# Optimization experiments

Hardware: AMD Instinct MI355X
Metric: run time of the kernel (lower is better)

The kernel has to match this reference:

```python
import jax
import jax.numpy as jnp
from jax import lax


D_MODEL = 1024
BATCH = 4
SEQ = 8192
DEPTH = 4

HEAD_DIM = 64
A_HEADS = 4
A_WIDTH = A_HEADS * HEAD_DIM
DILATED_PATTERNS = ((128, 1), (512, 4), (2048, 16))
ALIBI_MAX_EXP = 8.0
B_HEADS = 6
B_Q_RANK = 256
B_KV_RANK = 128
B_NOPE = 64
B_ROPE = 32
B_V = 64
B_QK = B_NOPE + B_ROPE
B_WIDTH = B_HEADS * B_V
C_HEADS = 6
C_KV_HEADS = 2
C_WIDTH = C_HEADS * HEAD_DIM
C_KV_WIDTH = C_KV_HEADS * HEAD_DIM
MIX_WIDTH = A_WIDTH + B_WIDTH + C_WIDTH

GRID_W = 64
ROPE_THETA = 10000.0
Q_BLOCK = 128
NORM_EPS = 1e-6
MASK_VALUE = -1e30

IN_SPLITS = (A_WIDTH, A_WIDTH, A_WIDTH, A_WIDTH,
             B_Q_RANK, B_KV_RANK, B_ROPE, B_WIDTH,
             C_WIDTH, C_KV_WIDTH, C_KV_WIDTH, C_WIDTH)
IN_COLS = sum(IN_SPLITS)


def rms_norm(x, g):
    x32 = x.astype(jnp.float32)
    y = x32 * lax.rsqrt(jnp.mean(x32 * x32, axis=-1, keepdims=True) + NORM_EPS)
    return (y * g.astype(jnp.float32)).astype(x.dtype)


def rope(x, pos):
    dr = x.shape[-1]
    half = dr // 2
    freqs = ROPE_THETA ** (-2.0 * jnp.arange(half, dtype=jnp.float32) / dr)
    ang = pos.astype(jnp.float32)[:, None] * freqs[None, :]
    cos = jnp.cos(ang)[:, None, :]
    sin = jnp.sin(ang)[:, None, :]
    x1 = x[..., :half].astype(jnp.float32)
    x2 = x[..., half:].astype(jnp.float32)
    return jnp.concatenate([x1 * cos - x2 * sin, x2 * cos + x1 * sin], axis=-1).astype(x.dtype)


def split_cols(proj):
    parts = []
    off = 0
    for w in IN_SPLITS:
        parts.append(proj[..., off:off + w])
        off += w
    return parts


def dense_attention(q, k, v):
    B, S, Hq, dk = q.shape
    Hkv = k.shape[2]
    G = Hq // Hkv
    dv = v.shape[-1]
    nblk = S // Q_BLOCK
    scale = dk ** -0.5
    qb = q.reshape(B, nblk, Q_BLOCK, Hkv, G, dk).transpose(1, 0, 2, 3, 4, 5)

    def one_block(qblk):
        s = jnp.einsum('bqkgd,bskd->bkgqs', qblk, k, preferred_element_type=jnp.float32) * scale
        p = jax.nn.softmax(s, axis=-1).astype(v.dtype)
        return jnp.einsum('bkgqs,bskd->bqkgd', p, v)

    out = lax.map(one_block, qb)
    return out.transpose(1, 0, 2, 3, 4, 5).reshape(B, S, Hq * dv)


def dilated_attention(q, k, v, slopes):
    B, S, H, hd = q.shape
    scale = hd ** -0.5
    outs = []
    lses = []
    for window, dil in DILATED_PATTERNS:
        half = window // (2 * dil)
        L = S // dil
        nb = -(-L // half)
        pad = nb * half - L

        def by_residue(a):
            return a.reshape(B, L, dil, H, hd)

        qd = jnp.pad(by_residue(q), ((0, 0), (0, pad), (0, 0), (0, 0), (0, 0)))
        qd = qd.reshape(B, nb, half, dil, H, hd)
        kp = jnp.pad(by_residue(k), ((0, 0), (half, pad + half), (0, 0), (0, 0), (0, 0)))
        vp = jnp.pad(by_residue(v), ((0, 0), (half, pad + half), (0, 0), (0, 0), (0, 0)))
        kp = kp.reshape(B, nb + 2, half, dil, H, hd)
        vp = vp.reshape(B, nb + 2, half, dil, H, hd)
        kw = jnp.concatenate([kp[:, :-2], kp[:, 1:-1], kp[:, 2:]], axis=2)
        vw = jnp.concatenate([vp[:, :-2], vp[:, 1:-1], vp[:, 2:]], axis=2)

        s = jnp.einsum('bnidhe,bnjdhe->bndhij', qd, kw, preferred_element_type=jnp.float32) * scale
        qi = jnp.arange(half)
        kj = jnp.arange(3 * half) - half
        delta = kj[None, :] - qi[:, None]
        key_pos = jnp.arange(nb)[:, None] * half + kj[None, :]
        valid = (jnp.abs(delta) <= half)[None] & ((key_pos >= 0) & (key_pos < L))[:, None, :]
        dist = (jnp.abs(delta) * dil).astype(jnp.float32)
        bias = -slopes[:, None, None] * dist[None]
        s = s + bias[None, None, None]
        s = jnp.where(valid[None, :, None, None], s, MASK_VALUE)
        m = jnp.max(s, axis=-1, keepdims=True)
        p = jnp.exp(s - m)
        den = jnp.sum(p, axis=-1, keepdims=True)
        o = jnp.einsum('bndhij,bnjdhe->bnidhe', (p / den).astype(v.dtype), vw)
        lse = (m + jnp.log(den))[..., 0]
        o = o.reshape(B, nb * half, dil, H, hd)[:, :L].reshape(B, S, H, hd)
        lse = lse.transpose(0, 1, 4, 2, 3).reshape(B, nb * half, dil, H)[:, :L].reshape(B, S, H)
        outs.append(o.astype(jnp.float32))
        lses.append(lse)
    w = jax.nn.softmax(jnp.stack(lses, axis=0), axis=0)
    out = jnp.sum(w[..., None] * jnp.stack(outs, axis=0), axis=0)
    return out.astype(q.dtype)


def setup_inputs(seed: int = 0) -> dict:
    key = jax.random.key(seed)
    ks = jax.random.split(key, 16)

    def nrm(k, shape, scale):
        return jax.random.normal(k, shape, jnp.float32) * scale

    def gain(k, shape):
        return 1.0 + 0.02 * jax.random.normal(k, shape, jnp.float32)

    return {
        'x': jax.random.normal(ks[0], (BATCH, SEQ, D_MODEL), jnp.float32),
        'norm_g': gain(ks[1], (DEPTH, D_MODEL)),
        'w_in': nrm(ks[2], (DEPTH, D_MODEL, IN_COLS), D_MODEL ** -0.5),
        'a_q_norm_g': gain(ks[3], (DEPTH, HEAD_DIM)),
        'a_k_norm_g': gain(ks[4], (DEPTH, HEAD_DIM)),
        'b_q_lat_norm_g': gain(ks[5], (DEPTH, B_Q_RANK)),
        'b_kv_lat_norm_g': gain(ks[6], (DEPTH, B_KV_RANK)),
        'w_b_q_up': nrm(ks[7], (DEPTH, B_Q_RANK, B_HEADS * B_QK), B_Q_RANK ** -0.5),
        'w_b_kv_up': nrm(ks[8], (DEPTH, B_KV_RANK, B_HEADS * (B_NOPE + B_V)), B_KV_RANK ** -0.5),
        'b_q_norm_g': gain(ks[9], (DEPTH, B_QK)),
        'b_k_norm_g': gain(ks[10], (DEPTH, B_QK)),
        'c_q_norm_g': gain(ks[11], (DEPTH, HEAD_DIM)),
        'c_k_norm_g': gain(ks[12], (DEPTH, HEAD_DIM)),
        'w_out': nrm(ks[13], (DEPTH, MIX_WIDTH, D_MODEL), MIX_WIDTH ** -0.5),
    }


def reference(x, norm_g, w_in, a_q_norm_g, a_k_norm_g, b_q_lat_norm_g, b_kv_lat_norm_g,
              w_b_q_up, w_b_kv_up, b_q_norm_g, b_k_norm_g, c_q_norm_g, c_k_norm_g, w_out):
    B, S, _ = x.shape
    t = jnp.arange(S)
    n_rows = S // GRID_W
    row = jnp.repeat(jnp.arange(n_rows), GRID_W)
    col = jnp.tile(jnp.arange(GRID_W), n_rows)
    slopes = 2.0 ** (-ALIBI_MAX_EXP * jnp.arange(1, A_HEADS + 1, dtype=jnp.float32) / A_HEADS)
    half_c = HEAD_DIM // 2

    for l in range(DEPTH):
        h = rms_norm(x, norm_g[l])
        proj = h @ w_in[l]
        (aq, ak, av, ag, bq_lat, bkv_lat, bk_pe, bg, cq, ck, cv, cg) = split_cols(proj)

        qa = rms_norm(aq.reshape(B, S, A_HEADS, HEAD_DIM), a_q_norm_g[l])
        ka = rms_norm(ak.reshape(B, S, A_HEADS, HEAD_DIM), a_k_norm_g[l])
        va = av.reshape(B, S, A_HEADS, HEAD_DIM)
        ya = dilated_attention(qa, ka, va, slopes).reshape(B, S, A_WIDTH) * jax.nn.silu(ag)

        qb = (rms_norm(bq_lat, b_q_lat_norm_g[l]) @ w_b_q_up[l]).reshape(B, S, B_HEADS, B_QK)
        kvb = (rms_norm(bkv_lat, b_kv_lat_norm_g[l]) @ w_b_kv_up[l]).reshape(B, S, B_HEADS, B_NOPE + B_V)
        k_nope = kvb[..., :B_NOPE]
        vb = kvb[..., B_NOPE:]
        k_pe = jnp.broadcast_to(bk_pe[:, :, None, :], (B, S, B_HEADS, B_ROPE))
        qb = rms_norm(qb, b_q_norm_g[l])
        kb = rms_norm(jnp.concatenate([k_nope, k_pe], axis=-1), b_k_norm_g[l])
        qb = jnp.concatenate([qb[..., :B_NOPE], rope(qb[..., B_NOPE:], t)], axis=-1)
        kb = jnp.concatenate([kb[..., :B_NOPE], rope(kb[..., B_NOPE:], t)], axis=-1)
        yb = dense_attention(qb, kb, vb) * jax.nn.silu(bg)

        qc = rms_norm(cq.reshape(B, S, C_HEADS, HEAD_DIM), c_q_norm_g[l])
        kc = rms_norm(ck.reshape(B, S, C_KV_HEADS, HEAD_DIM), c_k_norm_g[l])
        vc = cv.reshape(B, S, C_KV_HEADS, HEAD_DIM)
        qc = jnp.concatenate([rope(qc[..., :half_c], row), rope(qc[..., half_c:], col)], axis=-1)
        kc = jnp.concatenate([rope(kc[..., :half_c], row), rope(kc[..., half_c:], col)], axis=-1)
        yc = dense_attention(qc, kc, vc) * jax.nn.silu(cg)

        y = jnp.concatenate([ya, yb, yc], axis=-1)
        x = x + y @ w_out[l]
    return x
```

## Files before the change

### kernel.hip

```cpp
#include <hip/hip_runtime.h>
#include <hip/hip_cooperative_groups.h>
#include <stdint.h>
#include <cstdio>
namespace cg = cooperative_groups;

typedef __attribute__((ext_vector_type(8))) short bf16x8;
typedef __attribute__((ext_vector_type(4))) short s16x4;
typedef __attribute__((ext_vector_type(16))) float f32x16;
typedef __attribute__((ext_vector_type(2))) float f32x2;
typedef __attribute__((ext_vector_type(2))) __bf16 bf2;
typedef __attribute__((ext_vector_type(4))) unsigned u32x4;
typedef unsigned short u16;

#define DI __device__ __forceinline__
#define MFMA32(a, b, c) __builtin_amdgcn_mfma_f32_32x32x16_bf16((a), (b), (c), 0, 0, 0)

constexpr int S = 8192, T = 32768, DEPTH = 4;
constexpr int NIN = 2848, NINP = 2944;
constexpr float EPS = 1e-6f;
constexpr int NTH = 512, NWV = 8;
constexpr float LOG2E = 1.4426950408889634f;
constexpr float QSCALE64 = 0.125f * LOG2E;
constexpr float QSCALE96 = 0.10206207261596575f * LOG2E;
#ifndef NPHASE
// ... 274 lines not shown
  __syncthreads();
  stage(0, lds); stage(1, lds + STG);
  bf16x8 af0[2], wf0[4], af1[2], wf1[4];
  auto rd = [&](const char* buf, int s, bf16x8 (&af)[2], bf16x8 (&wf)[4]) {
#pragma unroll
    for (int a = 0; a < 2; ++a) af[a] = *(const bf16x8*)(buf + swz64(wm * 64 + a * 32 + r32, 2 * s + h));
#pragma unroll
    for (int b = 0; b < 4; ++b) wf[b] = *(const bf16x8*)(buf + 16384 + swz64(wn * 128 + b * 32 + r32, 2 * s + h));
  };
  auto mm = [&](const bf16x8 (&af)[2], const bf16x8 (&wf)[4]) {
#pragma unroll
    for (int a = 0; a < 2; ++a)
#pragma unroll
      for (int b = 0; b < 4; ++b) acc[a][b] = MFMA32(wf[b], af[a], acc[a][b]);
  };
  int cur = 0;
#pragma unroll 1
  for (int kt = 0; kt < nk; ++kt) {
    if (kt + 1 < nk) asm volatile("s_waitcnt vmcnt(4)" ::: "memory"); else asm volatile("s_waitcnt vmcnt(0)" ::: "memory");
    asm volatile("s_waitcnt lgkmcnt(0)" ::: "memory"); __builtin_amdgcn_s_barrier(); asm volatile("" ::: "memory");
    const char* buf = lds + cur * STG;
    { const int nx2 = cur == 0 ? 2 : cur - 1; if (kt + 2 < nk) stage(kt + 2, lds + nx2 * STG); }
    rd(buf, 0, af0, wf0);
    if (kt > 0) mm(af1, wf1);
    rd(buf, 1, af1, wf1);
    mm(af0, wf0);
#ifndef NO_SGB4
    __builtin_amdgcn_sched_group_barrier(0x100, 6, 0);
    __builtin_amdgcn_sched_group_barrier(0x008, 8, 0);
    __builtin_amdgcn_sched_group_barrier(0x100, 6, 0);
    __builtin_amdgcn_sched_group_barrier(0x008, 8, 0);
#endif
    cur = cur == 2 ? 0 : cur + 1;
  }
  mm(af1, wf1);
  asm volatile("s_waitcnt lgkmcnt(0)" ::: "memory"); __builtin_amdgcn_s_barrier(); asm volatile("" ::: "memory");
}

constexpr int WREG = 20480;
DI void stg4(char* wl, int rs, int trow, int colbyte, float a, float b, float c, float e) {
  *(uint2*)(wl + trow * rs + colbyte) = make_uint2(pk(a, b), pk(c, e));
}
template <int CH>
DI void flush_rows(const char* wl, int rs, int lane, char* dst0, size_t dstride) {
  asm volatile("" : "+v"(lane));
#pragma unroll
  for (int j = 0; j < CH; ++j) {
    const int idx = j * 64 + lane, row = idx / CH, ch = idx % CH;
    const uint4 t = *(const uint4*)(wl + row * rs + ch * 16);
    *(uint4*)(dst0 + (size_t)row * dstride + ch * 16) = t;
  }
}
DI void epi_gemm1(const Params& p, int l, const f32x16& a0, const f32x16& a1, int token, int trow, int cb, int h, char* wl) {
  constexpr int RS = 144;
  const int sp = token & 8191;
  const float rs = rsqrtf(p.sumsq_x[l * T + token] * (1.f / 1024.f) + EPS);
  float v[2][16];
#pragma unroll
  for (int i = 0; i < 16; ++i) { v[0][i] = a0[i] * rs; v[1][i] = a1[i] * rs; }
  if (cb < 512 || (cb >= 1792 && cb < 2304)) {
    float ss = 0.f;
#pragma unroll
    for (int i = 0; i < 16; ++i) ss += v[0][i] * v[0][i] + v[1][i] * v[1][i];
    ss = xsum32(ss);
    const float r = rsqrtf(ss * (1.f / 64.f) + EPS);
    const float* g; float qs = 1.f; bool rope = false;
    if (cb < 256)       { g = p.aq_g + l * 64; qs = QSCALE64; }
    else if (cb < 512)  { g = p.ak_g + l * 64; }
    else if (cb < 2176) { g = p.cq_g + l * 64; qs = QSCALE64; rope = true; }
    else                { g = p.ck_g + l * 64; rope = true; }
    const float rq = r * qs;
#pragma unroll
    for (int nb = 0; nb < 2; ++nb)
#pragma unroll
      for (int g4 = 0; g4 < 4; ++g4) {
        const float4 gg = *(const float4*)(g + nb * 32 + 8 * g4 + 4 * h);
        v[nb][4 * g4] *= rq * gg.x; v[nb][4 * g4 + 1] *= rq * gg.y; v[nb][4 * g4 + 2] *= rq * gg.z; v[nb][4 * g4 + 3] *= rq * gg.w;
      }
    if (rope) {
#pragma unroll
      for (int nb = 0; nb < 2; ++nb) {
        const int pos = nb == 0 ? (sp >> 6) : (sp & 63);
#pragma unroll
        for (int i = 0; i < 8; ++i) {
          const float2 cs = p.rope[pos * 16 + crow(i, h)];
          const float x1 = v[nb][i], x2 = v[nb][i + 8];
          v[nb][i] = x1 * cs.x - x2 * cs.y; v[nb][i + 8] = x2 * cs.x + x1 * cs.y;
        }
      }
    }
  } else if ((cb >= 512 && cb < 768) || (cb >= 2304 && cb < 2432)) {
  } else if (cb >= 1024 && cb < 1408) {
    float ss = 0.f;
#pragma unroll
    for (int i = 0; i < 16; ++i) ss += v[0][i] * v[0][i] + v[1][i] * v[1][i];
    ss = xsum32(ss);
    if (h == 0) atomicAdd((cb < 1280 ? p.ss_ql : p.ss_kvl) + l * T + token, ss);
  } else if (cb == 2816) {
    float ss = 0.f;
#pragma unroll
    for (int i = 0; i < 16; ++i) ss += v[0][i] * v[0][i];
    ss = xsum32(ss);
    if (h == 0) p.kpe_ss[token] = ss;
    const float* g = p.bk_g + l * 96 + 64;
#pragma unroll
    for (int i = 0; i < 8; ++i) {
      const int j = crow(i, h);
      const float2 cs = p.rope[sp * 16 + j];
      const float x1 = v[0][i] * g[j], x2 = v[0][i + 8] * g[16 + j];
      v[0][i] = x1 * cs.x - x2 * cs.y; v[0][i + 8] = x2 * cs.x + x1 * cs.y;
    }
#pragma unroll
    for (int g4 = 0; g4 < 4; ++g4)
      *(float4*)(wl + trow * RS + (8 * g4 + 4 * h) * 4) = make_float4(v[0][4 * g4], v[0][4 * g4 + 1], v[0][4 * g4 + 2], v[0][4 * g4 + 3]);
    return;
  } else {
#pragma unroll
    for (int nb = 0; nb < 2; ++nb)
#pragma unroll
      for (int i = 0; i < 16; ++i) { const float x = v[nb][i]; v[nb][i] = x / (1.f + __expf(-x)); }
  }
#pragma unroll
  for (int nb = 0; nb < 2; ++nb)
#pragma unroll
    for (int g4 = 0; g4 < 4; ++g4)
      stg4(wl, RS, trow, (nb * 32 + 8 * g4 + 4 * h) * 2, v[nb][4 * g4], v[nb][4 * g4 + 1], v[nb][4 * g4 + 2], v[nb][4 * g4 + 3]);
}

DI void gemm1_flush(const Params& p, int cb, int token0, const char* wl, int lane) {
  const int b = token0 >> 13, sp0 = token0 & 8191;
  char* dst; size_t dstride;
  if (cb < 256)       { dst = (char*)(p.Qa + ((size_t)(b * 4 + (cb >> 6)) * S + sp0) * 64); dstride = 128; }
  else if (cb < 512)  { dst = (char*)(p.Ka + ((size_t)(b * 4 + ((cb - 256) >> 6)) * S + sp0) * 64); dstride = 128; }
  else if (cb < 768)  { dst = (char*)(p.Va + ((size_t)(b * 4 + ((cb - 512) >> 6)) * S + sp0) * 64); dstride = 128; }
  else if (cb < 1024) { dst = (char*)(p.Gate + (size_t)token0 * 1024 + (cb - 768)); dstride = 2048; }
  else if (cb < 1280) { dst = (char*)(p.qlat + (size_t)token0 * 256 + (cb - 1024)); dstride = 512; }
  else if (cb < 1408) { dst = (char*)(p.kvlat + (size_t)token0 * 128 + (cb - 1280)); dstride = 256; }
  else if (cb < 1792) { dst = (char*)(p.Gate + (size_t)token0 * 1024 + 256 + (cb - 1408)); dstride = 2048; }
  else if (cb < 2176) { dst = (char*)(p.Qc + ((size_t)(b * 6 + ((cb - 1792) >> 6)) * S + sp0) * 64); dstride = 128; }
  else if (cb < 2304) { dst = (char*)(p.Kc + ((size_t)(b * 2 + ((cb - 2176) >> 6)) * S + sp0) * 64); dstride = 128; }
  else if (cb < 2432) { dst = (char*)(p.Vc + ((size_t)(b * 2 + ((cb - 2304) >> 6)) * S + sp0) * 64); dstride = 128; }
  else if (cb < 2816) { dst = (char*)(p.Gate + (size_t)token0 * 1024 + 640 + (cb - 2432)); dstride = 2048; }
  else                { dst = (char*)(p.R + (size_t)token0 * 32); dstride = 128; }
  flush_rows<8>(wl, 144, lane, dst, dstride);
}

DI void phase_gemm1(const KArgs& ka, int l, char* lds) {
  const Params p = make_params(ka);
  const int tid = otid(), wave = __builtin_amdgcn_readfirstlane(tid >> 6), lane = tid & 63, r32 = lane & 31, h = lane >> 5;
  const int wm = wave >> 1, wn = wave & 1;
  const u16* Wt = p.WinT + (size_t)l * NINP * 1024;
  char* wl = lds + wave * WREG;
  const int xcd = blockIdx.x & 7, jb = blockIdx.x >> 3, nbx = gridDim.x >> 3;
  const int nrnd = (192 - jb + nbx - 1) / nbx;
  for (int ir = 0; ir < nrnd; ++ir) {
    const int kr = (jb >= (nbx >> 1)) ? (ir == 0 ? nrnd - 1 : ir - 1) : ir;
    const int q = jb + kr * nbx;
    const int mt = xcd * 16 + (q & 15), nt = q >> 4;
    const int token0 = mt * 256 + wm * 64;
    if (nt < 11) {
      f32x16 acc[2][4];
      gemm_tile<4>(p.xg, 1024, Wt, 1024, mt * 256, nt * 256, lds, acc);
#pragma unroll
      for (int hf = 0; hf < 2; ++hf) {
        const int cb = nt * 256 + wn * 128 + hf * 64;
#pragma unroll
        for (int a = 0; a < 2; ++a) epi_gemm1(p, l, acc[a][2 * hf], acc[a][2 * hf + 1], token0 + a * 32 + r32, a * 32 + r32, cb, h, wl);
        gemm1_flush(p, cb, token0, wl, lane);
      }
    } else {
      f32x16 acc[2][2];
      gemm_tile<2>(p.xg, 1024, Wt, 1024, mt * 256, 2816, lds, acc);
      const int cb = 2816 + wn * 64;
      if (cb >= 2880) continue;
#pragma unroll
      for (int a = 0; a < 2; ++a) epi_gemm1(p, l, acc[a][0], acc[a][1], token0 + a * 32 + r32, a * 32 + r32, cb, h, wl);
      gemm1_flush(p, cb, token0, wl, lane);
    }
  }
}

DI void attn_a_block(const Params& p, int b, int head, int pat, int grp, char* lds) {
  const int tid = otid(), wave = __builtin_amdgcn_readfirstlane(tid >> 6), lane = tid & 63, r32 = lane & 31, h = lane >> 5;
  const int sh = 2 * pat, dil = 1 << sh, L = S >> sh, L32s = 8 - sh;
  const int wi0 = grp * 8, r = wi0 >> L32s, lb0 = (wi0 & ((1 << L32s) - 1)) * 32;
  const int l0 = lb0 + wave * 32, lbase = lb0 - 64;
  const size_t hb = (size_t)(b * 4 + head) * S;
  const u16* Qh = p.Qa + hb * 64; const u16* Kh = p.Ka + hb * 64; const u16* Vh = p.Va + hb * 64;
  char* Kimg = lds; char* Vimg = lds + 384 * 128;
#pragma unroll
  for (int q = 0; q < 6; ++q) {
    const int P = (wave * 6 + q) * 64 + lane, row = P >> 3, cp = P & 7;
    int lk = lbase + row; lk = lk < 0 ? 0 : (lk >= L ? L - 1 : lk);
    const size_t tok = (size_t)((lk << sh) + r) * 64;
    __builtin_amdgcn_global_load_lds((const unsigned*)(Kh + tok + ((cp ^ ((row >> 1) & 7)) << 3)), (unsigned __attribute__((address_space(3)))*)(Kimg + (wave * 6 + q) * 1024), 16, 0, 0);
    __builtin_amdgcn_global_load_lds((const unsigned*)(Vh + tok + ((cp ^ (((row >> 1) & 1) << 2)) << 3)), (unsigned __attribute__((address_space(3)))*)(Vimg + (wave * 6 + q) * 1024), 16, 0, 0);
  }
  bf16x8 qf[4];
  const int tq = ((l0 + r32) << sh) + r;
#pragma unroll
  for (int s = 0; s < 4; ++s) qf[s] = *(const bf16x8*)(Qh + (size_t)tq * 64 + 16 * s + 8 * h);
  f32x16 O0, O1;
#pragma unroll
  for (int i = 0; i < 16; ++i) { O0[i] = 0.f; O1[i] = 0.f; }
  float ls = 0.f;
  const float slope2 = exp2f(-2.f * (float)(head + 1)) * (float)dil * LOG2E;
  const int i16 = lane & 15, qq = i16 >> 2, pp = i16 & 3, blk = (lane >> 4) & 1, sw = (qq >> 1) & 1;
  const int vb0 = (4 * h + qq) * 128 + ((0 ^ sw) << 6) + (16 * blk + 4 * pp) * 2;
  const int vb1 = (4 * h + qq) * 128 + ((1 ^ sw) << 6) + (16 * blk + 4 * pp) * 2;
  asm volatile("s_waitcnt vmcnt(0)" ::: "memory");
  __syncthreads();
#pragma unroll
  for (int kb = 0; kb < 5; ++kb) {
    const int rowb = wave * 32 + kb * 32;
    const int ks = l0 - 64 + 32 * kb;
    f32x16 Sx;
#pragma unroll
    for (int i = 0; i < 16; ++i) Sx[i] = 0.f;
#pragma unroll
    for (int s = 0; s < 4; ++s) {
      const bf16x8 kf = *(const bf16x8*)(Kimg + swz(rowb + r32, 2 * s + h));
      Sx = MFMA32(kf, qf[s], Sx);
    }
#pragma unroll
    for (int i = 0; i < 16; ++i) {
      const int lkey = ks + crow(i, h);
      const int dl = lkey - (l0 + r32);
      const int ad = dl < 0 ? -dl : dl;
      const bool valid = (ad <= 64) && (lkey >= 0) && (lkey < L);
      const float pv = valid ? __builtin_amdgcn_exp2f(Sx[i] - slope2 * (float)ad) : 0.f;
      ls += pv; Sx[i] = pv;
    }
    bf16x8 pf[2];
#pragma unroll
    for (int st = 0; st < 2; ++st)
      pf[st] = pack8(Sx[8 * st], Sx[8 * st + 1], Sx[8 * st + 2], Sx[8 * st + 3], Sx[8 * st + 4], Sx[8 * st + 5], Sx[8 * st + 6], Sx[8 * st + 7]);
#pragma unroll
    for (int st = 0; st < 2; ++st) {
      const char* v0 = Vimg + vb0 + (rowb + st * 16) * 128;
      const char* v1 = Vimg + vb1 + (rowb + st * 16) * 128;
      const bf16x8 vf0 = cat4(trread(v0), trread(v0 + 8 * 128));
      const bf16x8 vf1 = cat4(trread(v1), trread(v1 + 8 * 128));
      O0 = MFMA32(vf0, pf[st], O0);
      O1 = MFMA32(vf1, pf[st], O1);
    }
  }
  const float lt = xsum32(ls);
  const size_t token = (size_t)b * S + tq;
  u16* d = p.PartA + ((size_t)pat * T + token) * 256 + head * 64;
#pragma unroll
  for (int g4 = 0; g4 < 4; ++g4) {
    st4(d + 8 * g4 + 4 * h, O0[4 * g4], O0[4 * g4 + 1], O0[4 * g4 + 2], O0[4 * g4 + 3]);
    st4(d + 32 + 8 * g4 + 4 * h, O1[4 * g4], O1[4 * g4 + 1], O1[4 * g4 + 2], O1[4 * g4 + 3]);
  }
  if (h == 0) p.lA[((size_t)pat * T + token) * 4 + head] = lt;
}

DI void phase_mla_up(const KArgs& ka, int l, char* lds) {
  const Params p = make_params(ka);
  const int tid = otid(), wave = __builtin_amdgcn_readfirstlane(tid >> 6), lane = tid & 63, r32 = lane & 31, h = lane >> 5;
  const int wm = wave >> 1, wn = wave & 1;
  const int xcd = blockIdx.x & 7, jb = blockIdx.x >> 3, nbx = gridDim.x >> 3;
  for (int q = jb; q < 144 + 192; q += nbx) {
    if (q >= 144) {
      __syncthreads();
      const int q3 = q - 144, bh = xcd * 2 + q3 / 96, r3 = q3 % 96, pat = r3 >> 5, grp = r3 & 31;
      attn_a_block(p, bh >> 2, bh & 3, pat, grp, lds);
      continue;
    }
    const int mtl = q / 9, cc = q % 9;
    if (cc < 3) {
      const int mt = xcd * 16 + mtl, nt = cc;
      f32x16 acc[2][3];
      gemm_tile<3>(p.qlat, 256, p.WqupT + (size_t)l * 576 * 256, 256, mt * 256, nt * 192, lds, acc);
      const int head = nt * 2 + wn;
      const float* g = p.bq_g + l * 96;
#pragma unroll
      for (int a = 0; a < 2; ++a) {
        const int token = mt * 256 + wm * 64 + a * 32 + r32, b = token >> 13, sp = token & 8191;
        const float rs = rsqrtf(p.ss_ql[l * T + token] * (1.f / 256.f) + EPS);
        float v[3][16]; float ss = 0.f;
#pragma unroll
        for (int nb = 0; nb < 3; ++nb)
#pragma unroll
          for (int i = 0; i < 16; ++i) { v[nb][i] = acc[a][nb][i] * rs; ss += v[nb][i] * v[nb][i]; }
        ss = xsum32(ss);
        const float r = rsqrtf(ss * (1.f / 96.f) + EPS);
#pragma unroll
        for (int nb = 0; nb < 3; ++nb)
#pragma unroll
          for (int i = 0; i < 16; ++i) v[nb][i] *= r * g[nb * 32 + crow(i, h)];
#pragma unroll
        for (int i = 0; i < 8; ++i) {
          const float2 cs = p.rope[sp * 16 + crow(i, h)];
          const float x1 = v[2][i], x2 = v[2][i + 8];
          v[2][i] = x1 * cs.x - x2 * cs.y; v[2][i + 8] = x2 * cs.x + x1 * cs.y;
        }
        u16* d = p.Qb + ((size_t)(b * 6 + head) * S + sp) * 96;
#pragma unroll
        for (int nb = 0; nb < 3; ++nb)
#pragma unroll
          for (int g4 = 0; g4 < 4; ++g4)
            st4(d + nb * 32 + 8 * g4 + 4 * h, v[nb][4 * g4] * QSCALE96, v[nb][4 * g4 + 1] * QSCALE96, v[nb][4 * g4 + 2] * QSCALE96, v[nb][4 * g4 + 3] * QSCALE96);
      }
    } else {
      const int mt = xcd * 16 + mtl, head = cc - 3;
      f32x16 acc[2][2];
      gemm_tile<2>(p.kvlat, 128, p.WkvupT + (size_t)l * 768 * 128, 128, mt * 256, head * 128, lds, acc);
      const float* g = p.bk_g + l * 96;
#pragma unroll
      for (int a = 0; a < 2; ++a) {
        const int token = mt * 256 + wm * 64 + a * 32 + r32, b = token >> 13, sp = token & 8191;
        const float rs = rsqrtf(p.ss_kvl[l * T + token] * (1.f / 128.f) + EPS);
        if (wn == 0) {
          float ss = 0.f;
#pragma unroll
          for (int nb = 0; nb < 2; ++nb)
#pragma unroll
            for (int i = 0; i < 16; ++i) { const float t = acc[a][nb][i] * rs; ss += t * t; }
          ss = xsum32(ss) + p.kpe_ss[token];
          const float r = rsqrtf(ss * (1.f / 96.f) + EPS);
          u16* dk = p.Kb + ((size_t)(b * 6 + head) * S + sp) * 96;
          const float rr = rs * r;
#pragma unroll
          for (int nb = 0; nb < 2; ++nb)
#pragma unroll
            for (int g4 = 0; g4 < 4; ++g4) {
              const int c = nb * 32 + 8 * g4 + 4 * h;
              st4(dk + c, acc[a][nb][4 * g4] * rr * g[c], acc[a][nb][4 * g4 + 1] * rr * g[c + 1], acc[a][nb][4 * g4 + 2] * rr * g[c + 2], acc[a][nb][4 * g4 + 3] * rr * g[c + 3]);
            }
          const float* Rr = p.R + (size_t)token * 32 + 16 * h;
#pragma unroll
          for (int q = 0; q < 4; ++q) {
            const float4 t = *(const float4*)(Rr + 4 * q);
            st4(dk + 64 + 16 * h + 4 * q, t.x * r, t.y * r, t.z * r, t.w * r);
          }
        } else {
          u16* dv = p.Vb + ((size_t)(b * 6 + head) * S + sp) * 64;
#pragma unroll
          for (int nb = 0; nb < 2; ++nb)
#pragma unroll
            for (int g4 = 0; g4 < 4; ++g4) {
              const int c = nb * 32 + 8 * g4 + 4 * h;
              st4(dv + c, acc[a][nb][4 * g4] * rs, acc[a][nb][4 * g4 + 1] * rs, acc[a][nb][4 * g4 + 2] * rs, acc[a][nb][4 * g4 + 3] * rs);
            }
        }
      }
    }
  }
}

DI void phase_outproj(const KArgs& ka, int l, char* lds) {
  const Params p = make_params(ka);
  const int tid = otid(), wave = __builtin_amdgcn_readfirstlane(tid >> 6), lane = tid & 63, r32 = lane & 31, h = lane >> 5;
  const int wm = wave >> 1, wn = wave & 1;
  const u16* Wt = p.WoutT + (size_t)l * 1024 * 1024;
  const float* xin = (l == 0) ? p.x : p.out;
  char* wl = lds + wave * WREG;
  constexpr int RS = 272;
  auto epi_half = [&](const f32x16& a00, const f32x16& a01, const f32x16& a10, const f32x16& a11, int token0, int col0) {
#pragma unroll
    for (int g4 = 0; g4 < 4; ++g4) {
      *(float4*)(wl + (r32) * RS + (8 * g4 + 4 * h) * 4) = make_float4(a00[4 * g4], a00[4 * g4 + 1], a00[4 * g4 + 2], a00[4 * g4 + 3]);
      *(float4*)(wl + (r32) * RS + (32 + 8 * g4 + 4 * h) * 4) = make_float4(a01[4 * g4], a01[4 * g4 + 1], a01[4 * g4 + 2], a01[4 * g4 + 3]);
      *(float4*)(wl + (32 + r32) * RS + (8 * g4 + 4 * h) * 4) = make_float4(a10[4 * g4], a10[4 * g4 + 1], a10[4 * g4 + 2], a10[4 * g4 + 3]);
      *(float4*)(wl + (32 + r32) * RS + (32 + 8 * g4 + 4 * h) * 4) = make_float4(a11[4 * g4], a11[4 * g4 + 1], a11[4 * g4 + 2], a11[4 * g4 + 3]);
    }
    int ln = lane; asm volatile("" : "+v"(ln));
    const int ch = ln & 15;
    float4 g = make_float4(0.f, 0.f, 0.f, 0.f);
    if (l < DEPTH - 1) g = *(const float4*)(p.norm_g + (l + 1) * 1024 + col0 + ch * 4);
#pragma unroll 4
    for (int j = 0; j < 16; ++j) {
      const int row = j * 4 + (ln >> 4);
      const float4 av = *(const float4*)(wl + row * RS + ch * 16);
      const size_t go = (size_t)(token0 + row) * 1024 + col0 + ch * 4;
      float4 xo = *(const float4*)(xin + go);
      xo.x += av.x; xo.y += av.y; xo.z += av.z; xo.w += av.w;
      *(float4*)(p.out + go) = xo;
      if (l < DEPTH - 1) {
        float ss = xo.x * xo.x + xo.y * xo.y + xo.z * xo.z + xo.w * xo.w;
        st4(p.xg + go, xo.x * g.x, xo.y * g.y, xo.z * g.z, xo.w * g.w);
        ss += __shfl_xor(ss, 1, 64); ss += __shfl_xor(ss, 2, 64); ss += __shfl_xor(ss, 4, 64); ss += __shfl_xor(ss, 8, 64);
        if (ch == 0) atomicAdd(p.sumsq_x + (l + 1) * T + token0 + row, ss);
      }
    }
  };
  const int xcd = blockIdx.x & 7, jb = blockIdx.x >> 3, nbx = gridDim.x >> 3;
  const bool stag = (jb >= (nbx >> 1)) && (jb + nbx < 64) && (jb + 2 * nbx >= 64);
  for (int step = 0; step < (stag ? 3 : 1); ++step) {
    for (int q = jb; q < 64; q += nbx) {
      const int mt = xcd * 16 + (q & 15), nt = q >> 4;
      const int token0 = mt * 256 + wm * 64;
      const bool first = (q == jb);
      if (stag && ((step == 1) != !first)) continue;
      if (stag && first) {
        const int n0 = nt * 256 + (step == 2 ? 128 : 0);
        f32x16 acc[2][2];
        gemm_tile<2>(p.y, 1024, Wt, 1024, mt * 256, n0, lds, acc);
        epi_half(acc[0][0], acc[0][1], acc[1][0], acc[1][1], token0, n0 + wn * 64);
      } else {
        f32x16 acc[2][4];
        gemm_tile<4>(p.y, 1024, Wt, 1024, mt * 256, nt * 256, lds, acc);
        epi_half(acc[0][0], acc[0][1], acc[1][0], acc[1][1], token0, nt * 256 + wn * 128);
        epi_half(acc[0][2], acc[0][3], acc[1][2], acc[1][3], token0, nt * 256 + wn * 128 + 64);
      }
    }
  }
}

template <int DK>
DI void attn_dense_item(const u16* __restrict__ Qh, const u16* __restrict__ Kh, const u16* __restrict__ Vh,
                        const u16* __restrict__ gate, u16* __restrict__ yout, char* lds) {
  constexpr int KCH = DK / 8, NS = DK / 16;
  constexpr int KT = 256;
  constexpr int KBYTES = KT * DK * 2, BUF = KBYTES + KT * 128;
  constexpr int NKI = KT * KCH / 64 / NWV;
  constexpr int NVI = KT * 8 / 64 / NWV;
  const int tid = otid(), wave = __builtin_amdgcn_readfirstlane(tid >> 6), lane = tid & 63, r32 = lane & 31, h = lane >> 5;
  auto kswz = [&](int row) { return (DK == 64) ? ((row >> 1) & 7) : ((row >> 2) & 3); };
  auto koff = [&](int row, int ch) { return row * (DK * 2) + ((ch ^ kswz(row)) << 4); };
  bf16x8 qf[2][NS];
#pragma unroll
  for (int qb = 0; qb < 2; ++qb)
#pragma unroll
    for (int s = 0; s < NS; ++s) qf[qb][s] = *(const bf16x8*)(Qh + (size_t)(wave * 64 + qb * 32 + r32) * DK + s * 16 + h * 8);
  f32x16 O[2][2];
#pragma unroll
  for (int a = 0; a < 2; ++a)
#pragma unroll
    for (int b = 0; b < 2; ++b)
#pragma unroll
      for (int i = 0; i < 16; ++i) O[a][b][i] = 0.f;
  typedef __attribute__((ext_vector_type(4))) float f32x4_;
  f32x4_ L0 = {0.f, 0.f, 0.f, 0.f}, L1 = {0.f, 0.f, 0.f, 0.f};
  const short one_ = (lane == 0 || lane == 32 || lane == 17 || lane == 49) ? (short)0x3F80 : (short)0;
  const bf16x8 aones = {one_, one_, one_, one_, one_, one_, one_, one_};
  int ksrc[NKI], vsrc[NVI];
#pragma unroll
  for (int q = 0; q < NKI; ++q) { const int P = (wave * NKI + q) * 64 + lane, row = P / KCH, cp = P % KCH; ksrc[q] = row * DK + ((cp ^ kswz(row)) << 3); }
#pragma unroll
  for (int q = 0; q < NVI; ++q) { const int P = (wave * NVI + q) * 64 + lane, row = P >> 3, cp = P & 7; vsrc[q] = row * 64 + ((cp ^ (((row >> 1) & 1) << 2)) << 3); }
  auto stage = [&](int t, char* buf) {
#pragma unroll
    for (int q = 0; q < NKI; ++q)
      __builtin_amdgcn_global_load_lds((const unsigned*)(Kh + (size_t)t * KT * DK + ksrc[q]), (unsigned __attribute__((address_space(3)))*)(buf + (wave * NKI + q) * 1024), 16, 0, 0);
#pragma unroll
    for (int q = 0; q < NVI; ++q)
      __builtin_amdgcn_global_load_lds((const unsigned*)(Vh + (size_t)t * KT * 64 + vsrc[q]), (unsigned __attribute__((address_space(3)))*)(buf + KBYTES + (wave * NVI + q) * 1024), 16, 0, 0);
  };
  const int i16 = lane & 15, qq = i16 >> 2, pp = i16 & 3, blk = (lane >> 4) & 1;
  const int sw = (qq >> 1) & 1;
  int vbase[2];
  vbase[0] = KBYTES + (4 * h + qq) * 128 + ((0 ^ sw) << 6) + (16 * blk + 4 * pp) * 2;
  vbase[1] = KBYTES + (4 * h + qq) * 128 + ((1 ^ sw) << 6) + (16 * blk + 4 * pp) * 2;
  constexpr int NT = S / KT;
  stage(0, lds);
  if (wave < 4) __builtin_amdgcn_s_setprio(2); else __builtin_amdgcn_s_setprio(0);
  int cur = 0;
#pragma unroll 1
  for (int j = 0; j < NT; ++j) {
    asm volatile("s_waitcnt vmcnt(0)" ::: "memory");
    asm volatile("s_waitcnt lgkmcnt(0)" ::: "memory"); __builtin_amdgcn_s_barrier(); asm volatile("" ::: "memory");
    char* buf = lds + cur * BUF;
    if (j + 1 < NT) stage(j + 1, lds + (cur ^ 1) * BUF);
#pragma unroll
    for (int kb = 0; kb < KT / 32; ++kb) {
      f32x16 S0, S1;
#pragma unroll
      for (int i = 0; i < 16; ++i) { S0[i] = 0.f; S1[i] = 0.f; }
#pragma unroll
      for (int s = 0; s < NS; ++s) {
        const bf16x8 kf = *(const bf16x8*)(buf + koff(kb * 32 + r32, 2 * s + h));
        S0 = MFMA32(kf, qf[0][s], S0);
        S1 = MFMA32(kf, qf[1][s], S1);
      }
#pragma unroll
      for (int i = 0; i < 16; ++i) S0[i] = __builtin_amdgcn_exp2f(S0[i]);
#pragma unroll
      for (int i = 0; i < 16; ++i) S1[i] = __builtin_amdgcn_exp2f(S1[i]);
      bf16x8 pf0[2], pf1[2];
#pragma unroll
      for (int st = 0; st < 2; ++st) {
        pf0[st] = pack8(S0[8 * st], S0[8 * st + 1], S0[8 * st + 2], S0[8 * st + 3], S0[8 * st + 4], S0[8 * st + 5], S0[8 * st + 6], S0[8 * st + 7]);
        pf1[st] = pack8(S1[8 * st], S1[8 * st + 1], S1[8 * st + 2], S1[8 * st + 3], S1[8 * st + 4], S1[8 * st + 5], S1[8 * st + 6], S1[8 * st + 7]);
      }
#pragma unroll
      for (int st = 0; st < 2; ++st) {
        L0 = __builtin_amdgcn_mfma_f32_16x16x32_bf16(aones, pf0[st], L0, 0, 0, 0);
        L1 = __builtin_amdgcn_mfma_f32_16x16x32_bf16(aones, pf1[st], L1, 0, 0, 0);
      }
#pragma unroll
      for (int st = 0; st < 2; ++st)
#pragma unroll
        for (int db = 0; db < 2; ++db) {
          const char* vp = buf + vbase[db] + (kb * 32 + st * 16) * 128;
          const bf16x8 vf = cat4(trread(vp), trread(vp + 8 * 128));
          O[0][db] = MFMA32(vf, pf0[st], O[0][db]);
          O[1][db] = MFMA32(vf, pf1[st], O[1][db]);
        }
    }
#ifdef SGB
#pragma unroll
    for (int g = 0; g < 16 + 2 * NS; ++g) {
      __builtin_amdgcn_sched_group_barrier(0x008, 1, 0);
      __builtin_amdgcn_sched_group_barrier(0x002, SGB, 0);
      __builtin_amdgcn_sched_group_barrier(0x100, 1, 0);
    }
#endif
    cur ^= 1;
  }
  asm volatile("s_waitcnt lgkmcnt(0)" ::: "memory"); __builtin_amdgcn_s_barrier(); asm volatile("" ::: "memory");
  __builtin_amdgcn_s_setprio(0);
#pragma unroll
  for (int qb = 0; qb < 2; ++qb) {
    const float la_ = __shfl(qb == 0 ? L0[0] : L1[0], r32 & 15, 64), lb_ = __shfl(qb == 0 ? L0[1] : L1[1], r32 & 15, 64);
    const float inv = 1.f / (r32 < 16 ? la_ : lb_);
    const size_t ro = (size_t)(wave * 64 + qb * 32 + r32) * 1024;
#pragma unroll
    for (int db = 0; db < 2; ++db)
#pragma unroll
      for (int g4 = 0; g4 < 4; ++g4) {
        const int d = db * 32 + 8 * g4 + 4 * h;
        const uint2 gg = *(const uint2*)(gate + ro + d);
        st4(yout + ro + d, O[qb][db][4 * g4] * inv * bflo(gg.x), O[qb][db][4 * g4 + 1] * inv * bfhi(gg.x),
            O[qb][db][4 * g4 + 2] * inv * bflo(gg.y), O[qb][db][4 * g4 + 3] * inv * bfhi(gg.y));
      }
  }
}

DI void phase_attn(const KArgs& ka, char* lds) {
  const Params p = make_params(ka);
  const int wave = __builtin_amdgcn_readfirstlane(otid() >> 6);
#ifndef AMASK
#define AMASK 7
#endif
  const int xcd = blockIdx.x & 7, jb = blockIdx.x >> 3, nbx = gridDim.x >> 3;
  for (int q = jb; q < 128; q += nbx) {
    __syncthreads();
    if (q < 48) {
      if (!(AMASK & 1)) continue;
      const int qb = q & 15, bh = xcd + 8 * (q >> 4);
      const size_t ro = (size_t)bh * S;
      const int b = bh / 6, head = bh % 6;
      const size_t tok0 = (size_t)b * S + qb * 512;
      attn_dense_item<96>(p.Qb + (ro + qb * 512) * 96, p.Kb + ro * 96, p.Vb + ro * 64,
                          p.Gate + tok0 * 1024 + 256 + head * 64, p.y + tok0 * 1024 + 256 + head * 64, lds);
    } else if (q < 96) {
      if (!(AMASK & 2)) continue;
      const int q2 = q - 48, qb = q2 & 15, b = xcd >> 1, kvh = xcd & 1, head = kvh * 3 + (q2 >> 4), bh = b * 6 + head;
      const size_t tok0 = (size_t)b * S + qb * 512;
      const size_t kro = (size_t)(b * 2 + kvh) * S;
      attn_dense_item<64>(p.Qc + ((size_t)bh * S + qb * 512) * 64, p.Kc + kro * 64, p.Vc + kro * 64,
                          p.Gate + tok0 * 1024 + 640 + head * 64, p.y + tok0 * 1024 + 640 + head * 64, lds);
    } else if (q >= 112) {
      const int mt = xcd * 16 + (q - 112);
      const ALoadY al{p.y, p.PartA, p.lA, p.Gate};
      int t2 = otid();
// ... 120 lines not shown
```

Before: 6.336 ms.

## Simplify dilated attention masking; drop staggered scheduling in GEMM phases

The dilated-attention softmax loop now computes the key distance in float from constant offsets, so the window test is applied only on the first and last key blocks. The sequence-bounds check runs only for edge tiles. The in-projection and out-projection phases go back to a plain strided tile loop, dropping the round-rotation and split-tile staggering meant to balance load across blocks. This cuts integer ALU work in the attention inner loop but may bring back tail imbalance in the GEMM phases.

```diff
diff --git a/kernel.hip b/kernel.hip
--- a/kernel.hip
+++ b/kernel.hip
@@ -450,10 +450,7 @@
   const u16* Wt = p.WinT + (size_t)l * NINP * 1024;
   char* wl = lds + wave * WREG;
   const int xcd = blockIdx.x & 7, jb = blockIdx.x >> 3, nbx = gridDim.x >> 3;
-  const int nrnd = (192 - jb + nbx - 1) / nbx;
-  for (int ir = 0; ir < nrnd; ++ir) {
-    const int kr = (jb >= (nbx >> 1)) ? (ir == 0 ? nrnd - 1 : ir - 1) : ir;
-    const int q = jb + kr * nbx;
+  for (int q = jb; q < 192; q += nbx) {
     const int mt = xcd * 16 + (q & 15), nt = q >> 4;
     const int token0 = mt * 256 + wm * 64;
     if (nt < 11) {
@@ -503,6 +500,8 @@
   for (int i = 0; i < 16; ++i) { O0[i] = 0.f; O1[i] = 0.f; }
   float ls = 0.f;
   const float slope2 = exp2f(-2.f * (float)(head + 1)) * (float)dil * LOG2E;
+  const float basef = (float)(4 * h - r32);
+  const bool edge = (lbase < 0) || (lbase + 384 > L);
   const int i16 = lane & 15, qq = i16 >> 2, pp = i16 & 3, blk = (lane >> 4) & 1, sw = (qq >> 1) & 1;
   const int vb0 = (4 * h + qq) * 128 + ((0 ^ sw) << 6) + (16 * blk + 4 * pp) * 2;
   const int vb1 = (4 * h + qq) * 128 + ((1 ^ sw) << 6) + (16 * blk + 4 * pp) * 2;
@@ -522,13 +521,17 @@
     }
 #pragma unroll
     for (int i = 0; i < 16; ++i) {
-      const int lkey = ks + crow(i, h);
-      const int dl = lkey - (l0 + r32);
-      const int ad = dl < 0 ? -dl : dl;
-      const bool valid = (ad <= 64) && (lkey >= 0) && (lkey < L);
-      const float pv = valid ? __builtin_amdgcn_exp2f(Sx[i] - slope2 * (float)ad) : 0.f;
-      ls += pv; Sx[i] = pv;
-    }
+      const float dlf = (float)(32 * kb - 64 + (i & 3) + 8 * (i >> 2)) + basef;
+      float pv = __builtin_amdgcn_exp2f(fmaf(-slope2, fabsf(dlf), Sx[i]));
+      if (kb == 0 || kb == 4) pv = (fabsf(dlf) <= 64.f) ? pv : 0.f;
+      Sx[i] = pv;
+    }
+    if (edge) {
+#pragma unroll
+      for (int i = 0; i < 16; ++i) { const int lkey = ks + crow(i, h); Sx[i] = (lkey >= 0 && lkey < L) ? Sx[i] : 0.f; }
+    }
+#pragma unroll
+    for (int i = 0; i < 16; ++i) ls += Sx[i];
     bf16x8 pf[2];
 #pragma unroll
     for (int st = 0; st < 2; ++st)
@@ -656,52 +659,41 @@
   const float* xin = (l == 0) ? p.x : p.out;
   char* wl = lds + wave * WREG;
   constexpr int RS = 272;
-  auto epi_half = [&](const f32x16& a00, const f32x16& a01, const f32x16& a10, const f32x16& a11, int token0, int col0) {
-#pragma unroll
-    for (int g4 = 0; g4 < 4; ++g4) {
-      *(float4*)(wl + (r32) * RS + (8 * g4 + 4 * h) * 4) = make_float4(a00[4 * g4], a00[4 * g4 + 1], a00[4 * g4 + 2], a00[4 * g4 + 3]);
-      *(float4*)(wl + (r32) * RS + (32 + 8 * g4 + 4 * h) * 4) = make_float4(a01[4 * g4], a01[4 * g4 + 1], a01[4 * g4 + 2], a01[4 * g4 + 3]);
-      *(float4*)(wl + (32 + r32) * RS + (8 * g4 + 4 * h) * 4) = make_float4(a10[4 * g4], a10[4 * g4 + 1], a10[4 * g4 + 2], a10[4 * g4 + 3]);
-      *(float4*)(wl + (32 + r32) * RS + (32 + 8 * g4 + 4 * h) * 4) = make_float4(a11[4 * g4], a11[4 * g4 + 1], a11[4 * g4 + 2], a11[4 * g4 + 3]);
-    }
-    int ln = lane; asm volatile("" : "+v"(ln));
-    const int ch = ln & 15;
-    float4 g = make_float4(0.f, 0.f, 0.f, 0.f);
-    if (l < DEPTH - 1) g = *(const float4*)(p.norm_g + (l + 1) * 1024 + col0 + ch * 4);
+  const int xcd = blockIdx.x & 7, jb = blockIdx.x >> 3, nbx = gridDim.x >> 3;
+  for (int q = jb; q < 64; q += nbx) {
+    const int mt = xcd * 16 + (q & 15), nt = q >> 4;
+    f32x16 acc[2][4];
+    gemm_tile<4>(p.y, 1024, Wt, 1024, mt * 256, nt * 256, lds, acc);
+    const int token0 = mt * 256 + wm * 64;
+#pragma unroll
+    for (int hf = 0; hf < 2; ++hf) {
+      const int col0 = nt * 256 + wn * 128 + hf * 64;
+#pragma unroll
+      for (int a = 0; a < 2; ++a)
+#pragma unroll
+        for (int nb = 0; nb < 2; ++nb)
+#pragma unroll
+          for (int g4 = 0; g4 < 4; ++g4)
+            *(float4*)(wl + (a * 32 + r32) * RS + (nb * 32 + 8 * g4 + 4 * h) * 4) =
+                make_float4(acc[a][2 * hf + nb][4 * g4], acc[a][2 * hf + nb][4 * g4 + 1], acc[a][2 * hf + nb][4 * g4 + 2], acc[a][2 * hf + nb][4 * g4 + 3]);
+      int ln = lane; asm volatile("" : "+v"(ln));
+      const int ch = ln & 15;
+      float4 g = make_float4(0.f, 0.f, 0.f, 0.f);
+      if (l < DEPTH - 1) g = *(const float4*)(p.norm_g + (l + 1) * 1024 + col0 + ch * 4);
 #pragma unroll 4
-    for (int j = 0; j < 16; ++j) {
-      const int row = j * 4 + (ln >> 4);
-      const float4 av = *(const float4*)(wl + row * RS + ch * 16);
-      const size_t go = (size_t)(token0 + row) * 1024 + col0 + ch * 4;
-      float4 xo = *(const float4*)(xin + go);
-      xo.x += av.x; xo.y += av.y; xo.z += av.z; xo.w += av.w;
-      *(float4*)(p.out + go) = xo;
-      if (l < DEPTH - 1) {
-        float ss = xo.x * xo.x + xo.y * xo.y + xo.z * xo.z + xo.w * xo.w;
-        st4(p.xg + go, xo.x * g.x, xo.y * g.y, xo.z * g.z, xo.w * g.w);
-        ss += __shfl_xor(ss, 1, 64); ss += __shfl_xor(ss, 2, 64); ss += __shfl_xor(ss, 4, 64); ss += __shfl_xor(ss, 8, 64);
-        if (ch == 0) atomicAdd(p.sumsq_x + (l + 1) * T + token0 + row, ss);
-      }
-    }
-  };
-  const int xcd = blockIdx.x & 7, jb = blockIdx.x >> 3, nbx = gridDim.x >> 3;
-  const bool stag = (jb >= (nbx >> 1)) && (jb + nbx < 64) && (jb + 2 * nbx >= 64);
-  for (int step = 0; step < (stag ? 3 : 1); ++step) {
-    for (int q = jb; q < 64; q += nbx) {
-      const int mt = xcd * 16 + (q & 15), nt = q >> 4;
-      const int token0 = mt * 256 + wm * 64;
-      const bool first = (q == jb);
-      if (stag && ((step == 1) != !first)) continue;
-      if (stag && first) {
-        const int n0 = nt * 256 + (step == 2 ? 128 : 0);
-        f32x16 acc[2][2];
-        gemm_tile<2>(p.y, 1024, Wt, 1024, mt * 256, n0, lds, acc);
-        epi_half(acc[0][0], acc[0][1], acc[1][0], acc[1][1], token0, n0 + wn * 64);
-      } else {
-        f32x16 acc[2][4];
-        gemm_tile<4>(p.y, 1024, Wt, 1024, mt * 256, nt * 256, lds, acc);
-        epi_half(acc[0][0], acc[0][1], acc[1][0], acc[1][1], token0, nt * 256 + wn * 128);
-        epi_half(acc[0][2], acc[0][3], acc[1][2], acc[1][3], token0, nt * 256 + wn * 128 + 64);
+      for (int j = 0; j < 16; ++j) {
+        const int row = j * 4 + (ln >> 4);
+        const float4 av = *(const float4*)(wl + row * RS + ch * 16);
+        const size_t go = (size_t)(token0 + row) * 1024 + col0 + ch * 4;
+        float4 xo = *(const float4*)(xin + go);
+        xo.x += av.x; xo.y += av.y; xo.z += av.z; xo.w += av.w;
+        *(float4*)(p.out + go) = xo;
+        if (l < DEPTH - 1) {
+          float ss = xo.x * xo.x + xo.y * xo.y + xo.z * xo.z + xo.w * xo.w;
+          st4(p.xg + go, xo.x * g.x, xo.y * g.y, xo.z * g.z, xo.w * g.w);
+          ss += __shfl_xor(ss, 1, 64); ss += __shfl_xor(ss, 2, 64); ss += __shfl_xor(ss, 4, 64); ss += __shfl_xor(ss, 8, 64);
+          if (ch == 0) atomicAdd(p.sumsq_x + (l + 1) * T + token0 + row, ss);
+        }
       }
     }
   }
```

Result: no change. 6.242 ms, median of 2 (-1.5%).
